# Performance work log

Hardware: AMD Instinct MI355X
Metric: run time of the kernel (lower is better)

The kernel has to match this reference:

```python
import math
import jax, jax.numpy as jnp
from jax import lax
import numpy as np

D_MODEL = 1024
BATCH = 32
SEQ = 2048
DEPTH = 2

HEAD_DIM = 64
A_HEADS = 6
IDX_HEADS = 8
IDX_DIM = 64
A_TOPK_MAX = 256
A_Q_BLOCK = 128
B_SLOTS = 4
B_PATTERNS = ((128, 1), (512, 4), (2048, 16))
B_GROUPS = 3
B_PAD = 2048
B_Q_BLOCK = 64
C_HEADS = 6
C_BLOCK = 256
C_TOPK = 3
C_Q_CHUNK = 32
N_BUCKETS = 32
MAX_DISTANCE = 2048
N_BIAS_HEADS = A_HEADS + B_GROUPS * B_SLOTS + C_HEADS
D_FF = 4 * D_MODEL
PLE_DIM = 256
N_BRANCH = 3
ALPHA = (2 * DEPTH) ** 0.25
BETA = (8 * DEPTH) ** -0.25
LN_EPS = 1e-5
NEG = -1e30

IN_WIDTHS = (
    A_HEADS * HEAD_DIM, HEAD_DIM, HEAD_DIM,
    IDX_HEADS * IDX_DIM, IDX_DIM, IDX_HEADS,
    B_GROUPS * B_SLOTS * HEAD_DIM, B_SLOTS * HEAD_DIM, B_SLOTS * HEAD_DIM,
    C_HEADS * HEAD_DIM, C_HEADS * HEAD_DIM, C_HEADS * HEAD_DIM,
)
D_IN = sum(IN_WIDTHS)
SPLIT_POINTS = tuple(int(c) for c in np.cumsum(IN_WIDTHS)[:-1])


def layer_norm(x, g, b):
    xf = x.astype(jnp.float32)
    mu = jnp.mean(xf, axis=-1, keepdims=True)
    var = jnp.mean(jnp.square(xf - mu), axis=-1, keepdims=True)
    return ((xf - mu) * lax.rsqrt(var + LN_EPS) * g + b).astype(x.dtype)


def rel_bucket(dist):
    n = jnp.maximum(dist, 0)
    max_exact = N_BUCKETS // 2
    nf = jnp.maximum(n, 1).astype(jnp.float32)
    large = max_exact + (jnp.log(nf / max_exact) / math.log(MAX_DISTANCE / max_exact)
                         * (N_BUCKETS - max_exact)).astype(jnp.int32)
    large = jnp.minimum(large, N_BUCKETS - 1)
    return jnp.where(n < max_exact, n, large)


def masked_softmax(logits, mask):
    return jax.nn.softmax(jnp.where(mask, logits.astype(jnp.float32), NEG), axis=-1)


def dsa_mixer(q, k, v, iq, ik, iw, bias_tab):
    bsz, s_len = q.shape[0], q.shape[1]
    topk = min(A_TOPK_MAX, s_len // 4)
    scale = HEAD_DIM ** -0.5
    iscale = IDX_DIM ** -0.5
    kpos = jnp.arange(s_len)
    qloc = jnp.arange(A_Q_BLOCK)

    def block(t0):
        qb = lax.dynamic_slice_in_dim(q, t0, A_Q_BLOCK, axis=1)
        iqb = lax.dynamic_slice_in_dim(iq, t0, A_Q_BLOCK, axis=1)
        iwb = lax.dynamic_slice_in_dim(iw, t0, A_Q_BLOCK, axis=1)
        tpos = t0 + qloc
        sc = jnp.einsum('bqhd,bsd->bqhs', iqb, ik) * iscale
        index = jnp.einsum('bqh,bqhs->bqs', iwb, jax.nn.relu(sc)).astype(jnp.float32)
        causal = kpos[None, :] <= tpos[:, None]
        index = jnp.where(causal[None], index, -jnp.inf)
        _, sel = lax.top_k(index, topk)
        ksel = jax.vmap(lambda kb, ib: kb[ib])(k, sel)
        vsel = jax.vmap(lambda vb, ib: vb[ib])(v, sel)
        dist = tpos[None, :, None] - sel
        bias = jnp.moveaxis(bias_tab[rel_bucket(dist)], -1, 2)
        logits = jnp.einsum('bqhd,bqkd->bqhk', qb, ksel).astype(jnp.float32) * scale + bias
        probs = masked_softmax(logits, (dist >= 0)[:, :, None, :])
        return jnp.einsum('bqhk,bqkd->bqhd', probs.astype(v.dtype), vsel)

    starts = jnp.arange(s_len // A_Q_BLOCK) * A_Q_BLOCK
    out = lax.map(block, starts)
    return jnp.moveaxis(out, 0, 1).reshape(bsz, s_len, A_HEADS * HEAD_DIM)


def dilated_mixer(q, k, v, bias_tab):
    bsz, s_len = q.shape[0], q.shape[1]
    scale = HEAD_DIM ** -0.5
    kp = jnp.pad(k, ((0, 0), (B_PAD, 0), (0, 0), (0, 0)))
    vp = jnp.pad(v, ((0, 0), (B_PAD, 0), (0, 0), (0, 0)))
    qloc = jnp.arange(B_Q_BLOCK)

    def block(t0):
        qb = lax.dynamic_slice_in_dim(q, t0, B_Q_BLOCK, axis=1)
        tpos = t0 + qloc
        maxes, denoms, outs = [], [], []
        for g, (win, dil) in enumerate(B_PATTERNS):
            offs = jnp.arange(win // dil + 1) * dil
            kc = lax.dynamic_slice_in_dim(kp, t0 + B_PAD - win, B_Q_BLOCK + win, axis=1)
            vc = lax.dynamic_slice_in_dim(vp, t0 + B_PAD - win, B_Q_BLOCK + win, axis=1)
            lidx = qloc[:, None] + win - offs[None, :]
            kg = kc[:, lidx]
            vg = vc[:, lidx]
            bias = bias_tab[rel_bucket(offs), g * B_SLOTS:(g + 1) * B_SLOTS].T
            logits = jnp.einsum('bqhd,bqjhd->bqhj', qb[:, :, g], kg).astype(jnp.float32) * scale + bias
            valid = (tpos[:, None] - offs[None, :]) >= 0
            logits = jnp.where(valid[None, :, None, :], logits, NEG)
            m = jnp.max(logits, axis=-1, keepdims=True)
            e = jnp.exp(logits - m)
            den = jnp.sum(e, axis=-1, keepdims=True)
            outs.append(jnp.einsum('bqhj,bqjhd->bqhd', (e / den).astype(v.dtype), vg))
            maxes.append(m)
            denoms.append(den)
        m_all = jnp.stack(maxes)
        wts = jnp.stack(denoms) * jnp.exp(m_all - jnp.max(m_all, axis=0, keepdims=True))
        wts = wts / jnp.sum(wts, axis=0, keepdims=True)
        return jnp.sum(wts.astype(v.dtype) * jnp.stack(outs), axis=0)

    starts = jnp.arange(s_len // B_Q_BLOCK) * B_Q_BLOCK
    out = lax.map(block, starts)
    return jnp.moveaxis(out, 0, 1).reshape(bsz, s_len, B_SLOTS * HEAD_DIM)


def moba_mixer(q, k, v, bias_tab):
    bsz, s_len, n_h, dh = q.shape
    scale = dh ** -0.5
    nblk = -(-s_len // C_BLOCK)
    pad = nblk * C_BLOCK - s_len
    kp = jnp.pad(k, ((0, 0), (0, pad), (0, 0), (0, 0)))
    vp = jnp.pad(v, ((0, 0), (0, pad), (0, 0), (0, 0)))
    kb = kp.reshape(bsz, nblk, C_BLOCK, n_h, dh)
    k_mean = jnp.mean(kb, axis=2)
    kbh = jnp.moveaxis(kb, 3, 1)
    vbh = jnp.moveaxis(vp.reshape(bsz, nblk, C_BLOCK, n_h, dh), 3, 1)
    ntop = min(C_TOPK, nblk)
    bi = jnp.arange(bsz)[:, None, None, None]
    hi = jnp.arange(n_h)[None, None, :, None]
    tab_h = bias_tab.T
    kin = jnp.arange(C_BLOCK)
    qloc = jnp.arange(C_Q_CHUNK)

    def chunk(t0):
        qc = lax.dynamic_slice_in_dim(q, t0, C_Q_CHUNK, axis=1)
        tpos = t0 + qloc
        cur = t0 // C_BLOCK
        gate = jnp.einsum('bqhd,bnhd->bqhn', qc, k_mean).astype(jnp.float32)
        gate = jnp.where(jnp.arange(nblk) < cur, gate, -jnp.inf)
        _, sel = lax.top_k(gate, ntop)
        ksel = kbh[bi, hi, sel]
        vsel = vbh[bi, hi, sel]
        dist_sel = tpos[None, :, None, None, None] - (sel[..., None] * C_BLOCK + kin)
        bias_sel = tab_h[hi[..., None], rel_bucket(dist_sel)]
        l_sel = jnp.einsum('bqhd,bqhnkd->bqhnk', qc, ksel).astype(jnp.float32) * scale + bias_sel
        valid_sel = jnp.broadcast_to((sel < cur)[..., None], l_sel.shape)
        kown = lax.dynamic_slice_in_dim(kp, cur * C_BLOCK, C_BLOCK, axis=1)
        vown = lax.dynamic_slice_in_dim(vp, cur * C_BLOCK, C_BLOCK, axis=1)
        dist_own = tpos[:, None] - (cur * C_BLOCK + kin)[None, :]
        bias_own = jnp.moveaxis(bias_tab[rel_bucket(dist_own)], -1, 1)[None]
        l_own = jnp.einsum('bqhd,bkhd->bqhk', qc, kown).astype(jnp.float32) * scale + bias_own
        valid_own = jnp.broadcast_to((dist_own >= 0)[None, :, None, :], l_own.shape)
        n_sel = ntop * C_BLOCK
        logits = jnp.concatenate([l_sel.reshape(bsz, C_Q_CHUNK, n_h, n_sel), l_own], axis=-1)
        mask = jnp.concatenate([valid_sel.reshape(bsz, C_Q_CHUNK, n_h, n_sel), valid_own], axis=-1)
        probs = masked_softmax(logits, mask).astype(v.dtype)
        p_sel = probs[..., :n_sel].reshape(bsz, C_Q_CHUNK, n_h, ntop, C_BLOCK)
        p_own = probs[..., n_sel:]
        return (jnp.einsum('bqhnk,bqhnkd->bqhd', p_sel, vsel)
                + jnp.einsum('bqhk,bkhd->bqhd', p_own, vown))

    starts = jnp.arange(s_len // C_Q_CHUNK) * C_Q_CHUNK
    out = lax.map(chunk, starts)
    return jnp.moveaxis(out, 0, 1).reshape(bsz, s_len, n_h * dh)


def setup_inputs(seed: int = 0) -> dict:
    key = jax.random.key(seed)
    ks = jax.random.split(key, 20)

    def nrm(k, shape, fan_in, gain=1.0):
        return jax.random.normal(k, shape, jnp.float32) * (gain * fan_in ** -0.5)

    def small(k, shape, s=0.02):
        return jax.random.normal(k, shape, jnp.float32) * s

    a_w = A_HEADS * HEAD_DIM
    b_w = B_SLOTS * HEAD_DIM
    c_w = C_HEADS * HEAD_DIM
    return {
        "x": jax.random.normal(ks[0], (BATCH, SEQ, D_MODEL), jnp.float32),
        "p": jax.random.normal(ks[1], (DEPTH, BATCH, SEQ, PLE_DIM), jnp.float32),
        "w_in": nrm(ks[2], (DEPTH, D_MODEL, D_IN), D_MODEL),
        "w_gate": nrm(ks[3], (DEPTH, D_MODEL, N_BRANCH * D_MODEL), D_MODEL),
        "w_br_a": nrm(ks[4], (DEPTH, a_w, D_MODEL), a_w, BETA),
        "w_br_b": nrm(ks[5], (DEPTH, b_w, D_MODEL), b_w, BETA),
        "w_br_c": nrm(ks[6], (DEPTH, c_w, D_MODEL), c_w, BETA),
        "w_out": nrm(ks[7], (DEPTH, D_MODEL, D_MODEL), D_MODEL, BETA),
        "ln1_g": 1.0 + small(ks[8], (DEPTH, D_MODEL)),
        "ln1_b": small(ks[9], (DEPTH, D_MODEL)),
        "w_up": nrm(ks[10], (DEPTH, D_MODEL, D_FF), D_MODEL, BETA),
        "w_down": nrm(ks[11], (DEPTH, D_FF, D_MODEL), D_FF, BETA),
        "w_ple_gate": nrm(ks[12], (DEPTH, D_MODEL, D_MODEL), D_MODEL),
        "w_ple": nrm(ks[13], (DEPTH, PLE_DIM, D_MODEL), PLE_DIM, BETA),
        "ln2_g": 1.0 + small(ks[14], (DEPTH, D_MODEL)),
        "ln2_b": small(ks[15], (DEPTH, D_MODEL)),
        "rel_bias": small(ks[16], (N_BUCKETS, N_BIAS_HEADS), 0.1),
    }


def reference(x, p, w_in, w_gate, w_br_a, w_br_b, w_br_c, w_out, ln1_g, ln1_b,
              w_up, w_down, w_ple_gate, w_ple, ln2_g, ln2_b, rel_bias):
    bsz, s_len, _ = x.shape
    bias_a = rel_bias[:, :A_HEADS]
    bias_b = rel_bias[:, A_HEADS:A_HEADS + B_GROUPS * B_SLOTS]
    bias_c = rel_bias[:, A_HEADS + B_GROUPS * B_SLOTS:]
    for i in range(DEPTH):
        proj = x @ w_in[i]
        aq, ak, av, iq, ik, iw, bq, bk, bv, cq, ck, cv = jnp.split(proj, SPLIT_POINTS, axis=-1)
        o_a = dsa_mixer(aq.reshape(bsz, s_len, A_HEADS, HEAD_DIM), ak, av,
                        iq.reshape(bsz, s_len, IDX_HEADS, IDX_DIM), ik, iw, bias_a)
        o_b = dilated_mixer(bq.reshape(bsz, s_len, B_GROUPS, B_SLOTS, HEAD_DIM),
                            bk.reshape(bsz, s_len, B_SLOTS, HEAD_DIM),
                            bv.reshape(bsz, s_len, B_SLOTS, HEAD_DIM), bias_b)
        o_c = moba_mixer(cq.reshape(bsz, s_len, C_HEADS, HEAD_DIM),
                         ck.reshape(bsz, s_len, C_HEADS, HEAD_DIM),
                         cv.reshape(bsz, s_len, C_HEADS, HEAD_DIM), bias_c)
        gates = jax.nn.sigmoid(x @ w_gate[i]).reshape(bsz, s_len, N_BRANCH, D_MODEL)
        merged = (gates[:, :, 0] * (o_a @ w_br_a[i])
                  + gates[:, :, 1] * (o_b @ w_br_b[i])
                  + gates[:, :, 2] * (o_c @ w_br_c[i]))
        x = layer_norm(ALPHA * x + merged @ w_out[i], ln1_g[i], ln1_b[i])
        h = jnp.square(jax.nn.relu(x @ w_up[i])) @ w_down[i]
        ple = jax.nn.sigmoid(x @ w_ple_gate[i]) * (p[i] @ w_ple[i])
        x = layer_norm(ALPHA * x + h + ple, ln2_g[i], ln2_b[i])
    return x
```

## Files before the change

### kernel.hip

```cpp
#include <hip/hip_runtime.h>
#include <hip/hip_cooperative_groups.h>
#include <cstdio>
namespace cg = cooperative_groups;

#define LAS __attribute__((address_space(3)))
#define DI __device__ __forceinline__
typedef unsigned short bf16_t;
typedef short bf16x8 __attribute__((ext_vector_type(8)));
typedef float f32x2 __attribute__((ext_vector_type(2)));
typedef float f32x4 __attribute__((ext_vector_type(4)));
typedef float f32x16 __attribute__((ext_vector_type(16)));
typedef unsigned u32x2 __attribute__((ext_vector_type(2)));
typedef unsigned u32x4 __attribute__((ext_vector_type(4)));
typedef __bf16 bf2_t __attribute__((ext_vector_type(2)));

constexpr int MTOK = 65536, SEQ = 2048, DM = 1024, NB = 32, DFF = 4096, PLE = 256;
constexpr int RM_LD = 2816;
constexpr int C_AQ = 0, C_AK = 384, C_IQ = 448, C_IK = 960, C_BQ = 1024, C_BK = 1792, C_CQ = 2048, C_CK = 2432;
constexpr int T_ROWS = 768;
constexpr int R_AV = 0, R_BV = 64, R_CV = 320, R_IW = 704;
constexpr int NWIN = 3584;
constexpr float ALPHA = 1.41421356237309515f;
constexpr float LOG2E = 1.44269504088896341f;
constexpr float SC2 = 0.125f * LOG2E;
constexpr float NEGF = -1e30f;
constexpr int LDS_BYTES = 131072 + 16;

constexpr size_t WO_IN = 0;
constexpr size_t WO_G = WO_IN + (size_t)NWIN * 1024;
constexpr size_t WO_BA = WO_G + (size_t)3072 * 1024;
constexpr size_t WO_BB = WO_BA + (size_t)1024 * 384;
constexpr size_t WO_BC = WO_BB + (size_t)1024 * 256;
constexpr size_t WO_OUT = WO_BC + (size_t)1024 * 384;
constexpr size_t WO_UP = WO_OUT + (size_t)1024 * 1024;
constexpr size_t WO_DN = WO_UP + (size_t)4096 * 1024;
constexpr size_t WO_PG = WO_DN + (size_t)1024 * 4096;
constexpr size_t WO_PL = WO_PG + (size_t)1024 * 1024;
constexpr size_t W_LAYER = WO_PL + (size_t)1024 * 256;

constexpr size_t WS_WB = 0;
constexpr size_t WS_LUT = WS_WB + 2 * W_LAYER * 2;
constexpr size_t WS_KMEAN = WS_LUT + (size_t)24 * 2048 * 4;
constexpr size_t WS_MASK = WS_KMEAN + (size_t)32 * 6 * 8 * 64 * 4;
constexpr size_t WS_XB = WS_MASK + (size_t)MTOK * 64 * 4;
constexpr size_t WS_PB = WS_XB + (size_t)MTOK * 1024 * 2;
constexpr size_t WS_OABC = WS_PB + (size_t)2 * MTOK * 256 * 2;
constexpr size_t WS_R1 = WS_OABC + (size_t)MTOK * 1024 * 2;
constexpr size_t WS_BAR = WS_R1 + (size_t)MTOK * 4096 * 2;
constexpr size_t WS_END = WS_BAR + (size_t)3456 * 4;

struct Args {
    const float* in[17];
    float* out;
    unsigned char* ws;
    int ph_lo, ph_hi;
};

DI unsigned short f2bf(float f) { unsigned u = __float_as_uint(f); u += 0x7FFFu + ((u >> 16) & 1u); return (unsigned short)(u >> 16); }
DI unsigned pk2(float lo, float hi) { f32x2 v = {lo, hi}; bf2_t b = __builtin_convertvector(v, bf2_t); return __builtin_bit_cast(unsigned, b); }
DI float bf_lo(unsigned w) { return __uint_as_float(w << 16); }
DI float bf_hi(unsigned w) { return __uint_as_float(w & 0xFFFF0000u); }
DI float bf2f(bf16_t b) { return __uint_as_float(((unsigned)b) << 16); }
DI float sigmoidf_(float x) { return __builtin_amdgcn_rcpf(1.0f + __expf(-x)); }
#define MFMA32(a, b, c) __builtin_amdgcn_mfma_f32_32x32x16_bf16((a), (b), (c), 0, 0, 0)

namespace pg8 {
constexpr int BM = 256, BK = 64, HALF = 128, HTB = HALF * BK * 2, NXCD = 8, WGM = 8;
DI int lds_byte(int r, int c) { const int st = (r >> 4) * 2 + (c >> 5), rr = r & 15, cc = c & 31, ob = rr * 64 + cc * 2; return st * 1024 + (ob ^ (((ob >> 9) & 1) << 5)); }
DI void stage_rc(int b, int& R, int& C) { const int st = b / 1024, sb = b % 1024, swz = sb ^ (((sb >> 9) & 1) << 5); R = (st >> 1) * 16 + swz / 64; C = (st & 1) * 32 + (swz % 64) / 2; }
DI int perm32(int rho) { const int n = rho >> 4, i = rho & 15; return 8 * (i >> 2) + 4 * n + (i & 3); }

struct Unit { int pm, pn; };
struct Gemm { const bf16_t* A; const bf16_t* Bt; int lda, ldb, K; };

struct StaticOrder {
    int nM, nN, nwg, G, c;
    DI void init(int nM_, int nN_, int G_, int c_) { nM = nM_; nN = nN_; nwg = nM * nN; G = G_; c = c_; }
    DI bool next(int i, Unit& u) const {
        const long L = (long)i * G + c; if (L >= nwg) return false;
        int wgid = (int)L; { const int q = nwg / NXCD, r = nwg % NXCD, xcd = wgid % NXCD, off = wgid / NXCD; wgid = (xcd < r ? xcd * (q + 1) : r * (q + 1) + (xcd - r) * q) + off; }
        const int nig = WGM * nN, gid = wgid / nig, fm = gid * WGM, gsz = (nM - fm) < WGM ? (nM - fm) : WGM;
        u.pm = fm + ((wgid % nig) % gsz); u.pn = (wgid % nig) / gsz; return true;
// ... 35 lines not shown
#pragma unroll
                for (int bj = 0; bj < 2; ++bj) { const f32x4 v0 = acc[ai][bj][m][0], v1 = acc[ai][bj][m][1];
                    const u32x4 ob = *(const u32x4*)(obr + row * 3072 + b * 1024 + col0 + bj * HALF);
                    bf16_t* mp = mg + row * 1024 + col0 + bj * HALF;
                    float r[8];
                    r[0] = sigmoidf_(v0[0]) * bf_lo(ob.x); r[1] = sigmoidf_(v0[1]) * bf_hi(ob.x); r[2] = sigmoidf_(v0[2]) * bf_lo(ob.y); r[3] = sigmoidf_(v0[3]) * bf_hi(ob.y);
                    r[4] = sigmoidf_(v1[0]) * bf_lo(ob.z); r[5] = sigmoidf_(v1[1]) * bf_hi(ob.z); r[6] = sigmoidf_(v1[2]) * bf_lo(ob.w); r[7] = sigmoidf_(v1[3]) * bf_hi(ob.w);
                    if (b > 0) { const u32x4 pm_ = *(const u32x4*)mp;
                        r[0] += bf_lo(pm_.x); r[1] += bf_hi(pm_.x); r[2] += bf_lo(pm_.y); r[3] += bf_hi(pm_.y); r[4] += bf_lo(pm_.z); r[5] += bf_hi(pm_.z); r[6] += bf_lo(pm_.w); r[7] += bf_hi(pm_.w); }
                    u32x4 w; w.x = pk2(r[0], r[1]); w.y = pk2(r[2], r[3]); w.z = pk2(r[4], r[5]); w.w = pk2(r[6], r[7]);
                    *(u32x4*)mp = w; } }
    }
};
struct EpiT1 {
    static constexpr bool PERM = true;
    bf16_t* T;
    DI void operator()(const f32x4 (&acc)[2][2][4][2], const Unit& u, int wr, int wc, int fr, int fq) const {
        const int row0 = u.pm * BM + wr * 64 + fr, col0 = u.pn * BM + wc * 32 + 8 * fq;
#pragma unroll
        for (int ai = 0; ai < 2; ++ai)
#pragma unroll
            for (int m = 0; m < 4; ++m) { const size_t row = (size_t)(row0 + ai * HALF + m * 16);
#pragma unroll
                for (int bj = 0; bj < 2; ++bj) { const f32x4 v0 = acc[ai][bj][m][0], v1 = acc[ai][bj][m][1];
                    bf16_t* tp = T + row * 1024 + col0 + bj * HALF;
                    const u32x4 ob = *(const u32x4*)tp;
                    float r[8];
                    r[0] = sigmoidf_(v0[0]) * bf_lo(ob.x); r[1] = sigmoidf_(v0[1]) * bf_hi(ob.x); r[2] = sigmoidf_(v0[2]) * bf_lo(ob.y); r[3] = sigmoidf_(v0[3]) * bf_hi(ob.y);
                    r[4] = sigmoidf_(v1[0]) * bf_lo(ob.z); r[5] = sigmoidf_(v1[1]) * bf_hi(ob.z); r[6] = sigmoidf_(v1[2]) * bf_lo(ob.w); r[7] = sigmoidf_(v1[3]) * bf_hi(ob.w);
                    u32x4 w; w.x = pk2(r[0], r[1]); w.y = pk2(r[2], r[3]); w.z = pk2(r[4], r[5]); w.w = pk2(r[6], r[7]);
                    *(u32x4*)tp = w; } }
    }
};
template <bool HAS_T> struct EpiRes {
    static constexpr bool PERM = false;
    const float* xin; float* y; const bf16_t* T;
    DI void operator()(const f32x4 (&acc)[2][2][4][2], const Unit& u, int wr, int wc, int fr, int fq) const {
        const int row0 = u.pm * BM + wr * 64 + fr, col0 = u.pn * BM + wc * 32 + 4 * fq;
#pragma unroll
        for (int ai = 0; ai < 2; ++ai)
#pragma unroll
            for (int m = 0; m < 4; ++m) { const size_t ro = (size_t)(row0 + ai * HALF + m * 16) * 1024 + col0;
#pragma unroll
                for (int bj = 0; bj < 2; ++bj)
#pragma unroll
                    for (int n = 0; n < 2; ++n) { const size_t o = ro + bj * HALF + n * 16;
                        const f32x4 xv = *(const f32x4*)(xin + o); f32x4 r = acc[ai][bj][m][n] + xv * ALPHA;
                        if (HAS_T) { const u32x2 tv = *(const u32x2*)(T + o); r[0] += bf_lo(tv.x); r[1] += bf_hi(tv.x); r[2] += bf_lo(tv.y); r[3] += bf_hi(tv.y); }
                        *(f32x4*)(y + o) = r; } }
    }
};

template <class Epi, class Sched>
DI void gemm_phase(LAS unsigned char* lds, const Gemm g, const Sched& S, const Epi& E, const int tid) {
    const int wid = __builtin_amdgcn_readfirstlane(tid >> 6), lane = tid & 63, wr = wid >> 2, wc = wid & 3, fr = lane & 15, fq = lane >> 4;
    const int K = g.K, nt = K / BK;
    unsigned voffA_, voffB_;
    { int R, C; stage_rc(tid * 16, R, C); const int Rb = Epi::PERM ? ((R & ~31) + perm32(R & 31)) : R;
      voffA_ = (unsigned)(R * g.lda + C) * 2u; voffB_ = (unsigned)(Rb * g.ldb + C) * 2u; }
    const size_t p64offA = (size_t)64 * g.lda * 2, p64offB = (size_t)64 * g.ldb * 2;
    const size_t kstep = (size_t)(BK * 2);
    const size_t hstepA = (size_t)HALF * g.lda * 2, hstepB = (size_t)HALF * g.ldb * 2;
    const size_t tstepA = 2 * hstepA, tstepB = 2 * hstepB;
    const unsigned ldsw = (unsigned)wid * 1024u;
    const int aoff = lds_byte(wr * 64 + fr, fq * 8), boff = lds_byte(wc * 32 + fr, fq * 8);
#define PG8_SA(b, h) (((b) * 2 + (h)) * HTB)
#define PG8_SB(b, h) ((4 + (b) * 2 + (h)) * HTB)
#define PG8_STAGE(bufoff, gbase, voff) do { _Pragma("unroll") for (int _i = 0; _i < 2; ++_i) \
        __builtin_amdgcn_global_load_lds((const unsigned*)((const char*)(gbase) + (size_t)_i * p64##voff + (v##voff##_)), (LAS unsigned*)(lds + (bufoff) + ldsw + _i * 8192), 16, 0, 0); } while (0)
#define PG8_LDA(dst, b, h) do { _Pragma("unroll") for (int m = 0; m < 4; ++m) _Pragma("unroll") for (int k = 0; k < 2; ++k) dst[m][k] = *(const LAS bf16x8*)(lds + PG8_SA(b, h) + aoff + m * 2048 + k * 1024); } while (0)
#define PG8_LDB(dst, b, h) do { _Pragma("unroll") for (int n = 0; n < 2; ++n) _Pragma("unroll") for (int k = 0; k < 2; ++k) dst[n][k] = *(const LAS bf16x8*)(lds + PG8_SB(b, h) + boff + n * 2048 + k * 1024); } while (0)
#define PG8_MMA(ai, bj, At, Bt) do { __builtin_amdgcn_s_setprio(1); _Pragma("unroll") for (int m = 0; m < 4; ++m) _Pragma("unroll") for (int n = 0; n < 2; ++n) _Pragma("unroll") for (int k = 0; k < 2; ++k) \
        acc[ai][bj][m][n] = __builtin_amdgcn_mfma_f32_16x16x32_bf16(Bt[n][k], At[m][k], acc[ai][bj][m][n], 0, 0, 0); __builtin_amdgcn_s_setprio(0); } while (0)
#define PG8_WAIT_V(n) asm volatile("s_waitcnt vmcnt(" #n ")" ::: "memory")
#define PG8_WAIT_L(n) asm volatile("s_waitcnt lgkmcnt(" #n ")" ::: "memory")
#define PG8_BAR __builtin_amdgcn_s_barrier()
#define PG8_SCHED __builtin_amdgcn_sched_barrier(0)
    Unit cur, nxt; int ui = 0;
    if (!S.next(0, cur)) return;
    f32x4 acc[2][2][4][2];
#pragma unroll
    for (int a = 0; a < 2; ++a)
// ... 105 lines not shown
    int large = 16 + (int)(logf((float)n / 16.0f) / 4.852030263919617f * 16.0f);
    return large < 31 ? large : 31;
}
DI void phase_convert(const Args& a, unsigned char* shm, const int tid) {
    bf16_t* wb = (bf16_t*)(a.ws + WS_WB);
    for (int l = 0; l < 2; ++l) {
        bf16_t* w = wb + (size_t)l * W_LAYER;
        convT(shm, a.in[2] + (size_t)l * 1024 * 3528, 1024, 3528, w + WO_IN, NWIN, 1, tid);
        convT(shm, a.in[3] + (size_t)l * 1024 * 3072, 1024, 3072, w + WO_G, 3072, 0, tid);
        convT(shm, a.in[4] + (size_t)l * 384 * 1024, 384, 1024, w + WO_BA, 1024, 0, tid);
        convT(shm, a.in[5] + (size_t)l * 256 * 1024, 256, 1024, w + WO_BB, 1024, 0, tid);
        convT(shm, a.in[6] + (size_t)l * 384 * 1024, 384, 1024, w + WO_BC, 1024, 0, tid);
        convT(shm, a.in[7] + (size_t)l * 1024 * 1024, 1024, 1024, w + WO_OUT, 1024, 0, tid);
        convT(shm, a.in[10] + (size_t)l * 1024 * 4096, 1024, 4096, w + WO_UP, 4096, 0, tid);
        convT(shm, a.in[11] + (size_t)l * 4096 * 1024, 4096, 1024, w + WO_DN, 1024, 0, tid);
        convT(shm, a.in[12] + (size_t)l * 1024 * 1024, 1024, 1024, w + WO_PG, 1024, 0, tid);
        convT(shm, a.in[13] + (size_t)l * 256 * 1024, 256, 1024, w + WO_PL, 1024, 0, tid);
    }
    conv_vec(a.in[0], (bf16_t*)(a.ws + WS_XB), (size_t)MTOK * 1024 / 8, tid);
    conv_vec(a.in[1], (bf16_t*)(a.ws + WS_PB), (size_t)2 * MTOK * 256 / 8, tid);
    float* lut = (float*)(a.ws + WS_LUT);
    const float* rb = a.in[16];
    for (int i = blockIdx.x * 512 + tid; i < 24 * 2048; i += gridDim.x * 512) {
        const int hd = i >> 11, d = i & 2047;
        lut[i] = rb[rel_bucket(d) * 24 + hd] * LOG2E;
    }
}

DI float wave_sum(float v) {
#pragma unroll
    for (int o = 32; o >= 1; o >>= 1) v += __shfl_xor(v, o);
    return v;
}
DI void phase_ln(float* y, bf16_t* xb, const float* g, const float* b, const int tid) {
    const int wid = tid >> 6, lane = tid & 63;
    f32x4 gv[4], bv[4];
#pragma unroll
    for (int k = 0; k < 4; ++k) { gv[k] = *(const f32x4*)(g + k * 256 + lane * 4); bv[k] = *(const f32x4*)(b + k * 256 + lane * 4); }
    for (int row = blockIdx.x * 8 + wid; row < MTOK; row += gridDim.x * 8) {
        float* yp = y + (size_t)row * 1024;
        f32x4 v[4]; float s = 0.f;
#pragma unroll
        for (int k = 0; k < 4; ++k) { v[k] = *(const f32x4*)(yp + k * 256 + lane * 4); s += v[k][0] + v[k][1] + v[k][2] + v[k][3]; }
        const float mean = wave_sum(s) * (1.0f / 1024.0f);
        float q = 0.f;
#pragma unroll
        for (int k = 0; k < 4; ++k) { v[k] = v[k] - mean; q += v[k][0] * v[k][0] + v[k][1] * v[k][1] + v[k][2] * v[k][2] + v[k][3] * v[k][3]; }
        const float var = wave_sum(q) * (1.0f / 1024.0f);
        const float rs = 1.0f / sqrtf(var + 1e-5f);
#pragma unroll
        for (int k = 0; k < 4; ++k) { const f32x4 o = v[k] * rs * gv[k] + bv[k];
            *(f32x4*)(yp + k * 256 + lane * 4) = o;
            u32x2 w; w.x = pk2(o[0], o[1]); w.y = pk2(o[2], o[3]);
            *(u32x2*)(xb + (size_t)row * 1024 + k * 256 + lane * 4) = w; }
    }
}

DI int pi_row(int r) { return (r & 3) | (((r >> 3) & 1) << 2) | (((r >> 2) & 1) << 3) | (r & 16); }
DI void task_rot(int tau, int& b, int& qt) { b = tau >> 6; qt = ((tau & 63) + 8 * (tau >> 8)) & 63; }
DI bool task_map(int k, int& b, int& qt) {
    if (gridDim.x == 256) { if (k >= 8) return false; const int xcd = blockIdx.x & 7, slot = blockIdx.x >> 3; b = xcd + 8 * (k >> 1); qt = (k & 1) ? 63 - slot : slot; return true; }
    const int tau = blockIdx.x + k * gridDim.x; if (tau >= 2048) return false; task_rot(tau, b, qt); return true;
}

DI void a1_task(unsigned char* shm, const bf16_t* prm, const bf16_t* prt, unsigned* mask, int b, int qt, const int tid) {
    const int wid = __builtin_amdgcn_readfirstlane(tid >> 6), lane = tid & 63, r = lane & 31, h = lane >> 5;
    const int t0 = qt * 32, tok0 = b * SEQ;
    unsigned* cnt = (unsigned*)(shm + 33280);
#pragma unroll
    for (int p = 0; p < 4; ++p) { const int c = tid + p * 512, row = c >> 6, ch = c & 63;
        *(u32x4*)(shm + row * 1040 + ch * 16) = *(const u32x4*)(prm + (size_t)(tok0 + t0 + row) * RM_LD + C_IQ + ch * 8); }
    cnt[tid] = 0u; cnt[tid + 512] = 0u;
    float* wqs = (float*)(shm + 33280 + 4096);
    if (tid < 256) wqs[tid] = bf2f(prt[(size_t)(R_IW + (tid >> 5)) * MTOK + tok0 + t0 + (tid & 31)]);
    __syncthreads();
    unsigned key[8][16];
    const bf16_t* kp = prm + (size_t)(tok0 + pi_row(r)) * RM_LD + C_IK + 8 * h;
#pragma unroll
    for (int jt = 0; jt < 8; ++jt) {
        const int kt = wid + 8 * jt;
        if (kt <= qt) {
            const int s0 = kt * 32;
            bf16x8 kf[4];
#pragma unroll
            for (int ks = 0; ks < 4; ++ks) kf[ks] = *(const bf16x8*)(kp + (size_t)s0 * RM_LD + 16 * ks);
            float idx[16];
#pragma unroll
            for (int i = 0; i < 16; ++i) idx[i] = 0.f;
#pragma unroll 1
            for (int hh = 0; hh < 8; ++hh) {
                f32x16 acc;
#pragma unroll
                for (int i = 0; i < 16; ++i) acc[i] = 0.f;
                const unsigned char* qb = shm + r * 1040 + hh * 128 + 16 * h;
#pragma unroll
                for (int ks = 0; ks < 4; ++ks) { const bf16x8 qf = *(const bf16x8*)(qb + 32 * ks); acc = MFMA32(kf[ks], qf, acc); }
                const float wv = wqs[hh * 32 + r];
#pragma unroll
                for (int i = 0; i < 16; ++i) idx[i] = fmaf(wv, fmaxf(acc[i], 0.f), idx[i]);
            }
#pragma unroll
            for (int i = 0; i < 16; ++i) {
                const int s = s0 + 16 * (i >> 3) + 8 * h + (i & 7);
                const unsigned u = __float_as_uint(idx[i] + 0.0f);
                const unsigned k = (u & 0x80000000u) ? ~u : (u | 0x80000000u);
                key[jt][i] = (s <= t0 + r) ? k : 0u;
            }
        } else {
#pragma unroll
            for (int i = 0; i < 16; ++i) key[jt][i] = 0u;
        }
    }
    unsigned T = 0u;
    for (int bit = 31; bit >= 0; --bit) {
        const unsigned cand = T | (1u << bit);
        int c = 0;
#pragma unroll
        for (int jt = 0; jt < 8; ++jt)
#pragma unroll
            for (int i = 0; i < 16; ++i) c += (key[jt][i] >= cand) ? 1 : 0;
        c += __shfl_xor(c, 32);
        if (h == 0 && c) atomicAdd(&cnt[(31 - bit) * 32 + r], (unsigned)c);
        __syncthreads();
        if (cnt[(31 - bit) * 32 + r] >= 256u) T = cand;
    }
    if (T < 1u) T = 1u;
#pragma unroll
    for (int jt = 0; jt < 8; ++jt) {
        const int kt = wid + 8 * jt;
        if (kt <= qt) {
            unsigned part = 0u;
#pragma unroll
            for (int i = 0; i < 16; ++i) part |= (key[jt][i] >= T ? 1u : 0u) << (16 * (i >> 3) + 8 * h + (i & 7));
            part |= (unsigned)__shfl_xor((int)part, 32);
            if (h == 0) mask[(size_t)(tok0 + t0 + r) * 64 + kt] = part;
        }
    }
    __syncthreads();
}
DI void phase_a1(const Args& a, unsigned char* shm, const int tid) {
    const bf16_t* prm = (const bf16_t*)(a.ws + WS_R1);
    const bf16_t* prt = prm + (size_t)MTOK * RM_LD;
    unsigned* mask = (unsigned*)(a.ws + WS_MASK);
    float* kmean = (float*)(a.ws + WS_KMEAN);
    for (int k = 0;; ++k) { int b, qt; if (!task_map(k, b, qt)) break; a1_task(shm, prm, prt, mask, b, qt, tid); }
    for (int j = 2048 + blockIdx.x; j < 2048 + 192; j += gridDim.x) {
        {
            const int id = (j - 2048) * 8 + (tid >> 6), lane = tid & 63;
            const int b = id / 48, hd = (id >> 3) % 6, n = id & 7;
            const bf16_t* p = prm + (size_t)(b * SEQ + n * 256) * RM_LD + C_CK + hd * 64 + lane;
            float s = 0.f;
            for (int t = 0; t < 256; ++t) s += bf2f(p[(size_t)t * RM_LD]);
            kmean[(size_t)((b * 6 + hd) * 8 + n) * 64 + lane] = s * (1.0f / 256.0f);
        }
    }
}

// ... 29 lines not shown
    for (int i = 0; i < 16; ++i) {
        const int ci = 16 * (i >> 3) + (i & 7);
        const int dist = d0 - ci;
        bool v;
        if (MODE == 0) v = ((W >> ci) & 1u) != 0u;
        else if (MODE == 1) v = ((unsigned)dist <= (unsigned)win) && ((dist & dmask) == 0);
        else if (MODE == 2) v = lane_sel;
        else v = dist >= 0;
        const float bias = UNI ? ubias : lut[dist & 2047];
        float s = fmaf(sx[i], SC2, bias);
        s = v ? s : NEGF;
        sv[i] = s; mx = fmaxf(mx, s);
    }
    mx = fmaxf(mx, __shfl_xor(mx, 32));
    const float mnew = fmaxf(st.m, mx);
    const float msafe = (mnew > -1e29f) ? mnew : 0.f;
    if (__ballot(mnew > st.m) != 0ull) {
        const float alpha = __builtin_amdgcn_exp2f(st.m - msafe);
        st.l *= alpha; st.m = mnew;
#pragma unroll
        for (int i = 0; i < 16; ++i) { st.o0[i] *= alpha; st.o1[i] *= alpha; }
    }
    float ps = 0.f; float p[16];
#pragma unroll
    for (int i = 0; i < 16; ++i) { const float e = __builtin_amdgcn_exp2f(sv[i] - msafe); p[i] = e; ps += e; }
    st.l += ps;
    u32x4 w0, w1;
    w0.x = pk2(p[0], p[1]); w0.y = pk2(p[2], p[3]); w0.z = pk2(p[4], p[5]); w0.w = pk2(p[6], p[7]);
    w1.x = pk2(p[8], p[9]); w1.y = pk2(p[10], p[11]); w1.z = pk2(p[12], p[13]); w1.w = pk2(p[14], p[15]);
    const bf16x8 pf0 = __builtin_bit_cast(bf16x8, w0), pf1 = __builtin_bit_cast(bf16x8, w1);
    st.o0 = MFMA32(vf[0][0], pf0, st.o0); st.o0 = MFMA32(vf[0][1], pf1, st.o0);
    st.o1 = MFMA32(vf[1][0], pf0, st.o1); st.o1 = MFMA32(vf[1][1], pf1, st.o1);
}
template <int MODE>
DI void attn_range(const AttnCtx& c, const bf16x8 (&qf)[4], int lo, int hi, int t0, int d00, AttnSt& st, const unsigned* maskrow, int h8, int win, int dmask, bool lane_sel) {
    if (lo > hi) return;
    attn_dma(c, lo);
    unsigned Wn = 0u;
    if (MODE == 0) Wn = maskrow[lo];
#pragma unroll 1
    for (int kt = lo; kt <= hi; ++kt) {
        asm volatile("s_waitcnt vmcnt(0)" ::: "memory");
        bf16x8 kf[4], vf[2][2];
#pragma unroll
        for (int ks = 0; ks < 4; ++ks) kf[ks] = *(const LAS bf16x8*)(c.wl + 8192 + c.kfo[ks]);
#pragma unroll
        for (int mt = 0; mt < 2; ++mt)
#pragma unroll
            for (int s = 0; s < 2; ++s) vf[mt][s] = *(const LAS bf16x8*)(c.wl + 12288 + c.vfo[mt][s]);
        const unsigned W = Wn >> h8;
        const int dlo = t0 - kt * 32 - 31;
        float ub = 0.f; bool uni = false;
        if (dlo >= 182) { const unsigned ua = __builtin_amdgcn_readfirstlane(__float_as_uint(c.lut[dlo])), ue = __builtin_amdgcn_readfirstlane(__float_as_uint(c.lut[dlo + 62])); uni = (ua == ue); ub = __uint_as_float(ua); }
        asm volatile("s_waitcnt lgkmcnt(0)" ::: "memory");
        if (kt < hi) { attn_dma(c, kt + 1); if (MODE == 0) Wn = maskrow[kt + 1]; }
        if (false) attn_compute<MODE, true>(qf, kf, vf, kt, d00, c.lut, ub, st, W, win, dmask, lane_sel);
        else attn_compute<MODE, false>(qf, kf, vf, kt, d00, c.lut, 0.f, st, W, win, dmask, lane_sel);
    }
}

DI void load_lut(float* lut, const float* glut, int col, int lane) {
    __builtin_amdgcn_fence(__ATOMIC_ACQ_REL, "wavefront");
#pragma unroll
    for (int k = 0; k < 8; ++k) *(f32x4*)(lut + k * 256 + lane * 4) = *(const f32x4*)(glut + (size_t)col * 2048 + k * 256 + lane * 4);
    __builtin_amdgcn_fence(__ATOMIC_ACQ_REL, "wavefront");
    __builtin_amdgcn_wave_barrier();
}

DI void attn_job(const Args& a, unsigned char* wsh, LAS unsigned char* wl, int type, int b, int qt, int hd, const int tid) {
    const int lane = tid & 63, r = lane & 31, h = lane >> 5;
    const bf16_t* prm = (const bf16_t*)(a.ws + WS_R1);
    const bf16_t* prt = prm + (size_t)MTOK * RM_LD;
    const float* glut = (const float*)(a.ws + WS_LUT);
    const unsigned* mask = (const unsigned*)(a.ws + WS_MASK);
    const float* kmean = (const float*)(a.ws + WS_KMEAN);
    bf16_t* oabc = (bf16_t*)(a.ws + WS_OABC);
    float* lut = (float*)wsh;
    const int t0 = qt * 32, tok0 = b * SEQ;
    const int d00 = t0 + r - 8 * h, h8 = 8 * h;
    const unsigned* maskrow = mask + (size_t)(tok0 + t0 + r) * 64;
    AttnCtx c; c.wl = wl; c.lut = lut;
#pragma unroll
    for (int j = 0; j < 4; ++j) {
        const int rk = 8 * j + (lane >> 3), ck = (lane & 7) ^ ((rk >> 1) & 7);
        c.koff[j] = (unsigned)(pi_row(rk) * RM_LD + ck * 8) * 2u;
        const int rv = 16 * j + (lane >> 2), cv = (lane & 3) ^ ((rv >> 2) & 3);
        c.voff[j] = (unsigned)(rv * MTOK + cv * 8) * 2u;
        c.kfo[j] = r * 128 + (((2 * j + h) ^ ((r >> 1) & 7)) * 16);
    }
// ... 135 lines not shown
        } else {
            XB_SPIN(xb_ld(&bar[XB_XGEN(b.x)]) == gen, bar);
            __builtin_amdgcn_fence(__ATOMIC_ACQUIRE, "agent");
            asm volatile("s_waitcnt vmcnt(0)" ::: "memory");
        }
    }
    __syncthreads();
}

__global__ void __launch_bounds__(512, 2) mega_fwd(Args a_) {
    extern __shared__ __attribute__((aligned(16))) unsigned char shm[];
    cg::grid_group grid = cg::this_grid();
    LAS unsigned char* lds = (LAS unsigned char*)shm;
    const int G = gridDim.x, c = blockIdx.x;
#ifndef PROBE_REP
#define PROBE_REP -2
#endif
    const int ph_lo = a_.ph_lo, ph_hi = a_.ph_hi;
    const int wave_id = __builtin_amdgcn_readfirstlane(threadIdx.x >> 6);
    XcdBarrier xbar;
    { volatile LAS unsigned* st = (volatile LAS unsigned*)(lds + 131072);
      if (threadIdx.x == 0) { st[0] = 0u; st[1] = 0u; }
      __syncthreads();
      xbar.bar = (unsigned*)(a_.ws + WS_BAR); xbar.x = xb_xcc_id(); xbar.st = st;
      if (threadIdx.x == 0) (void)xb_add(&xbar.bar[XB_XCNT(xbar.x)], 1u); }
    for (int phx = 2 * ph_lo; phx < 2 * ph_hi; ++phx) {
        const int ph = phx >> 1;
        if (phx & 1) { const bool rep = (PROBE_REP == -1) ? (ph == 0) : (ph > 0 && (ph - 1) % 9 == PROBE_REP); if (!rep) continue; }
        const Args& a = a_;
        int tid = wave_id * 64 + (int)__builtin_amdgcn_mbcnt_hi(~0u, __builtin_amdgcn_mbcnt_lo(~0u, 0u)); asm volatile("" : "+v"(tid));
        bf16_t* xb = (bf16_t*)(a.ws + WS_XB);
        bf16_t* r1 = (bf16_t*)(a.ws + WS_R1);
        bf16_t* oabc = (bf16_t*)(a.ws + WS_OABC);
        if (ph == 0) phase_convert(a, shm, tid);
        else {
            const int l = (ph - 1) / 9, sp = (ph - 1) % 9;
            const bf16_t* w = (const bf16_t*)(a.ws + WS_WB) + (size_t)l * W_LAYER;
            const float* xin = (l == 0) ? a.in[0] : a.out;
            if (sp == 0) {
                { pg8::Gemm g{xb, w + WO_IN, 1024, 1024, 1024}; pg8::StaticOrder S; S.init(256, 11, G, c); pg8::EpiBf16<0> E{r1, RM_LD}; pg8::gemm_phase(lds, g, S, E, tid); }
                { pg8::Gemm g{w + WO_IN + (size_t)RM_LD * 1024, xb, 1024, 1024, 1024}; pg8::StaticOrder S; S.init(3, 256, G, c); pg8::EpiBf16<0> E{r1 + (size_t)MTOK * RM_LD, MTOK}; pg8::gemm_phase(lds, g, S, E, tid); }
            } else if (sp == 1) phase_a1(a, shm, tid);
            else if (sp == 2) phase_attn(a, shm, tid);
            else if (sp == 3) {
                pg8::StaticOrder S; S.init(256, 4, G, c);
                { pg8::Gemm g{oabc, w + WO_BA, 1024, 384, 384}; pg8::EpiBf16<0> E{r1, 3072}; pg8::gemm_phase(lds, g, S, E, tid); }
                { pg8::Gemm g{oabc + 384, w + WO_BB, 1024, 256, 256}; pg8::EpiBf16<0> E{r1 + 1024, 3072}; pg8::gemm_phase(lds, g, S, E, tid); }
                { pg8::Gemm g{oabc + 640, w + WO_BC, 1024, 384, 384}; pg8::EpiBf16<0> E{r1 + 2048, 3072}; pg8::gemm_phase(lds, g, S, E, tid); }
                { pg8::Gemm g{xb, w + WO_G, 1024, 1024, 1024}; pg8::Order3 S3; S3.base = S; pg8::EpiGate E{r1, r1 + (size_t)MTOK * 3072}; pg8::gemm_phase(lds, g, S3, E, tid); }
            } else if (sp == 4) {
                pg8::Gemm g{r1 + (size_t)MTOK * 3072, w + WO_OUT, 1024, 1024, 1024}; pg8::StaticOrder S; S.init(256, 4, G, c);
                pg8::EpiRes<false> E{xin, a.out, nullptr}; pg8::gemm_phase(lds, g, S, E, tid);
            } else if (sp == 5) phase_ln(a.out, xb, a.in[8] + l * 1024, a.in[9] + l * 1024, tid);
            else if (sp == 6) {
                { pg8::Gemm g{xb, w + WO_UP, 1024, 1024, 1024}; pg8::StaticOrder S; S.init(256, 16, G, c); pg8::EpiBf16<1> E{r1, 4096}; pg8::gemm_phase(lds, g, S, E, tid); }
                pg8::StaticOrder S; S.init(256, 4, G, c);
                { pg8::Gemm g{(const bf16_t*)(a.ws + WS_PB) + (size_t)l * MTOK * 256, w + WO_PL, 256, 256, 256}; pg8::EpiBf16<0> E{oabc, 1024}; pg8::gemm_phase(lds, g, S, E, tid); }
                { pg8::Gemm g{xb, w + WO_PG, 1024, 1024, 1024}; pg8::EpiT1 E{oabc}; pg8::gemm_phase(lds, g, S, E, tid); }
            } else if (sp == 7) {
                pg8::Gemm g{r1, w + WO_DN, 4096, 4096, 4096}; pg8::StaticOrder S; S.init(256, 4, G, c);
                pg8::EpiRes<true> E{a.out, a.out, oabc}; pg8::gemm_phase(lds, g, S, E, tid);
            } else phase_ln(a.out, xb, a.in[14] + l * 1024, a.in[15] + l * 1024, tid);
        }
        if (phx + 1 < 2 * ph_hi) { if (ph == 0) grid.sync(); else xcd_barrier(xbar, tid); }
    }
}

#ifndef N_LAUNCH_MODE
#define N_LAUNCH_MODE 1
#endif
extern "C" void kernel_launch(void* const* d_in, const int* in_sizes, int n_in, void* d_out, int out_size, void* d_ws, size_t ws_size, hipStream_t stream) {
    static int grid = 0;
    if (grid == 0) {
        if (n_in != 17 || out_size != MTOK * DM || ws_size < WS_END) { fprintf(stderr, "kernel_launch: unexpected shapes (n_in %d out %d ws %zu need %zu)\n", n_in, out_size, ws_size, (size_t)WS_END); grid = -1; return; }
        int dev = 0, cus = 0, per_cu = 0;
        hipGetDevice(&dev);
        hipDeviceGetAttribute(&cus, hipDeviceAttributeMultiprocessorCount, dev);
        if (hipFuncSetAttribute((const void*)mega_fwd, hipFuncAttributeMaxDynamicSharedMemorySize, LDS_BYTES) != hipSuccess) { fprintf(stderr, "kernel_launch: hipFuncSetAttribute failed\n"); grid = -1; return; }
        hipOccupancyMaxActiveBlocksPerMultiprocessor(&per_cu, (const void*)mega_fwd, 512, LDS_BYTES);
        if (per_cu < 1) { fprintf(stderr, "kernel_launch: occupancy query says %d\n", per_cu); per_cu = 1; }
        (void)hipGetLastError();
        grid = cus * per_cu;
    }
    if (grid < 0) return;
    if (hipMemsetAsync((char*)d_ws + WS_BAR, 0, (size_t)3456 * 4, stream) != hipSuccess) { fprintf(stderr, "kernel_launch: memset of the barrier words failed\n"); return; }
    Args a{};
    for (int i = 0; i < 17; ++i) a.in[i] = (const float*)d_in[i];
    a.out = (float*)d_out; a.ws = (unsigned char*)d_ws;
#if N_LAUNCH_MODE == 0
    for (int ph = 0; ph < 19; ++ph) {
        a.ph_lo = ph; a.ph_hi = ph + 1;
        hipLaunchKernelGGL(mega_fwd, dim3(grid), dim3(512), LDS_BYTES, stream, a);
    }
#else
    a.ph_lo = 0; a.ph_hi = 19;
// ... 6 lines not shown
```

Measured before the change: 9.574 ms.

## Defer LayerNorm application into residual epilogues, prefetch indexer keys, early-exit top-k radix

Non-final LayerNorm phases now write only the bf16 activations plus per-row mean and rstd, skipping the fp32 output write. The following residual GEMM epilogue rebuilds the normalized fp32 input from the raw buffer and the stats, which removes one full fp32 activation write per LN. The indexer top-k now prefetches the next key tile, skips the radix threshold search when there are fewer candidates than needed, and exits the bit loop once exactly 256 keys are selected. Dilated attention with a nonzero dilation mask takes a new sparse compute path that only processes every fourth logit. This adds complexity and slightly different rounding order.

```diff
diff --git a/kernel.hip b/kernel.hip
--- a/kernel.hip
+++ b/kernel.hip
@@ -47,7 +47,8 @@
 constexpr size_t WS_OABC = WS_PB + (size_t)2 * MTOK * 256 * 2;
 constexpr size_t WS_R1 = WS_OABC + (size_t)MTOK * 1024 * 2;
 constexpr size_t WS_BAR = WS_R1 + (size_t)MTOK * 4096 * 2;
-constexpr size_t WS_END = WS_BAR + (size_t)3456 * 4;
+constexpr size_t WS_STATS = WS_BAR + (size_t)4096 * 4;
+constexpr size_t WS_END = WS_STATS + (size_t)MTOK * 2 * 4;
 
 struct Args {
     const float* in[17];
@@ -149,22 +150,30 @@
                     *(u32x4*)tp = w; } }
     }
 };
-template <bool HAS_T> struct EpiRes {
+template <bool HAS_T, bool LNX> struct EpiRes {
     static constexpr bool PERM = false;
-    const float* xin; float* y; const bf16_t* T;
+    const float* xin; float* y; const bf16_t* T; const float* stats; const float* lg; const float* lb;
     DI void operator()(const f32x4 (&acc)[2][2][4][2], const Unit& u, int wr, int wc, int fr, int fq) const {
         const int row0 = u.pm * BM + wr * 64 + fr, col0 = u.pn * BM + wc * 32 + 4 * fq;
 #pragma unroll
-        for (int ai = 0; ai < 2; ++ai)
-#pragma unroll
-            for (int m = 0; m < 4; ++m) { const size_t ro = (size_t)(row0 + ai * HALF + m * 16) * 1024 + col0;
-#pragma unroll
-                for (int bj = 0; bj < 2; ++bj)
-#pragma unroll
-                    for (int n = 0; n < 2; ++n) { const size_t o = ro + bj * HALF + n * 16;
-                        const f32x4 xv = *(const f32x4*)(xin + o); f32x4 r = acc[ai][bj][m][n] + xv * ALPHA;
+        for (int bj = 0; bj < 2; ++bj)
+#pragma unroll
+            for (int n = 0; n < 2; ++n) {
+                const int col = col0 + bj * HALF + n * 16;
+                f32x4 gv = {1.f, 1.f, 1.f, 1.f}, bv = {0.f, 0.f, 0.f, 0.f};
+                if (LNX) { gv = *(const f32x4*)(lg + col); bv = *(const f32x4*)(lb + col); }
+#pragma unroll
+                for (int ai = 0; ai < 2; ++ai)
+#pragma unroll
+                    for (int m = 0; m < 4; ++m) {
+                        const int row = row0 + ai * HALF + m * 16;
+                        const size_t o = (size_t)row * 1024 + col;
+                        f32x4 xv = *(const f32x4*)(xin + o);
+                        if (LNX) { const f32x2 sm = *(const f32x2*)(stats + 2 * (size_t)row); xv = (xv - sm[0]) * sm[1] * gv + bv; }
+                        f32x4 r = acc[ai][bj][m][n] + xv * ALPHA;
                         if (HAS_T) { const u32x2 tv = *(const u32x2*)(T + o); r[0] += bf_lo(tv.x); r[1] += bf_hi(tv.x); r[2] += bf_lo(tv.y); r[3] += bf_hi(tv.y); }
-                        *(f32x4*)(y + o) = r; } }
+                        *(f32x4*)(y + o) = r; }
+            }
     }
 };
 
@@ -336,7 +345,8 @@
     for (int o = 32; o >= 1; o >>= 1) v += __shfl_xor(v, o);
     return v;
 }
-DI void phase_ln(float* y, bf16_t* xb, const float* g, const float* b, const int tid) {
+template <bool FINAL>
+DI void phase_ln(float* y, bf16_t* xb, float* stats, const float* g, const float* b, const int tid) {
     const int wid = tid >> 6, lane = tid & 63;
     f32x4 gv[4], bv[4];
 #pragma unroll
@@ -352,11 +362,11 @@
         for (int k = 0; k < 4; ++k) { v[k] = v[k] - mean; q += v[k][0] * v[k][0] + v[k][1] * v[k][1] + v[k][2] * v[k][2] + v[k][3] * v[k][3]; }
         const float var = wave_sum(q) * (1.0f / 1024.0f);
         const float rs = 1.0f / sqrtf(var + 1e-5f);
+        if (!FINAL && lane == 0) { f32x2 sm = {mean, rs}; *(f32x2*)(stats + 2 * (size_t)row) = sm; }
 #pragma unroll
         for (int k = 0; k < 4; ++k) { const f32x4 o = v[k] * rs * gv[k] + bv[k];
-            *(f32x4*)(yp + k * 256 + lane * 4) = o;
-            u32x2 w; w.x = pk2(o[0], o[1]); w.y = pk2(o[2], o[3]);
-            *(u32x2*)(xb + (size_t)row * 1024 + k * 256 + lane * 4) = w; }
+            if (FINAL) *(f32x4*)(yp + k * 256 + lane * 4) = o;
+            else { u32x2 w; w.x = pk2(o[0], o[1]); w.y = pk2(o[2], o[3]); *(u32x2*)(xb + (size_t)row * 1024 + k * 256 + lane * 4) = w; } }
     }
 }
 
@@ -380,14 +390,22 @@
     __syncthreads();
     unsigned key[8][16];
     const bf16_t* kp = prm + (size_t)(tok0 + pi_row(r)) * RM_LD + C_IK + 8 * h;
+    bf16x8 kf[4];
+    if (wid <= qt) {
+#pragma unroll
+        for (int ks = 0; ks < 4; ++ks) kf[ks] = *(const bf16x8*)(kp + (size_t)(wid * 32) * RM_LD + 16 * ks);
+    }
 #pragma unroll
     for (int jt = 0; jt < 8; ++jt) {
         const int kt = wid + 8 * jt;
         if (kt <= qt) {
             const int s0 = kt * 32;
-            bf16x8 kf[4];
-#pragma unroll
-            for (int ks = 0; ks < 4; ++ks) kf[ks] = *(const bf16x8*)(kp + (size_t)s0 * RM_LD + 16 * ks);
+            bf16x8 kn[4];
+            const bool hn = (jt < 7) && (kt + 8 <= qt);
+            if (hn) {
+#pragma unroll
+                for (int ks = 0; ks < 4; ++ks) kn[ks] = *(const bf16x8*)(kp + (size_t)(s0 + 256) * RM_LD + 16 * ks);
+            }
             float idx[16];
 #pragma unroll
             for (int i = 0; i < 16; ++i) idx[i] = 0.f;
@@ -410,23 +428,36 @@
                 const unsigned k = (u & 0x80000000u) ? ~u : (u | 0x80000000u);
                 key[jt][i] = (s <= t0 + r) ? k : 0u;
             }
+            if (hn) {
+#pragma unroll
+                for (int ks = 0; ks < 4; ++ks) kf[ks] = kn[ks];
+            }
         } else {
 #pragma unroll
             for (int i = 0; i < 16; ++i) key[jt][i] = 0u;
         }
     }
     unsigned T = 0u;
-    for (int bit = 31; bit >= 0; --bit) {
-        const unsigned cand = T | (1u << bit);
-        int c = 0;
-#pragma unroll
-        for (int jt = 0; jt < 8; ++jt)
-#pragma unroll
-            for (int i = 0; i < 16; ++i) c += (key[jt][i] >= cand) ? 1 : 0;
-        c += __shfl_xor(c, 32);
-        if (h == 0 && c) atomicAdd(&cnt[(31 - bit) * 32 + r], (unsigned)c);
-        __syncthreads();
-        if (cnt[(31 - bit) * 32 + r] >= 256u) T = cand;
+    if (qt >= 8) {
+        const int nheld = (qt >= wid) ? ((qt - wid) >> 3) + 1 : 0;
+        bool done = false;
+        for (int bit = 31; bit >= 0; --bit) {
+            const unsigned cand = T | (1u << bit);
+            int c = 0;
+#pragma unroll
+            for (int jt = 0; jt < 8; ++jt) {
+                if (jt < nheld) {
+#pragma unroll
+                    for (int i = 0; i < 16; ++i) c += (key[jt][i] >= cand) ? 1 : 0;
+                }
+            }
+            c += __shfl_xor(c, 32);
+            if (h == 0 && c) atomicAdd(&cnt[(31 - bit) * 32 + r], (unsigned)c);
+            __syncthreads();
+            const unsigned tot = cnt[(31 - bit) * 32 + r];
+            if (!done) { if (tot >= 256u) T = cand; if (tot == 256u) done = true; }
+            if (__ballot(!done) == 0ull) break;
+        }
     }
     if (T < 1u) T = 1u;
 #pragma unroll
@@ -522,6 +553,49 @@
     st.o0 = MFMA32(vf[0][0], pf0, st.o0); st.o0 = MFMA32(vf[0][1], pf1, st.o0);
     st.o1 = MFMA32(vf[1][0], pf0, st.o1); st.o1 = MFMA32(vf[1][1], pf1, st.o1);
 }
+DI void attn_compute_sp4(const bf16x8 (&qf)[4], const bf16x8 (&kf)[4], const bf16x8 (&vf)[2][2], int kt, int d00, const float* lut, AttnSt& st, int win, int dmask) {
+    const int s0 = kt * 32;
+    f32x16 sx;
+#pragma unroll
+    for (int i = 0; i < 16; ++i) sx[i] = 0.f;
+#pragma unroll
+    for (int ks = 0; ks < 4; ++ks) sx = MFMA32(kf[ks], qf[ks], sx);
+    const int d0 = d00 - s0, e = d0 & 3;
+    const bool e0 = (e == 0), e1 = (e == 1), e2 = (e == 2);
+    float sv[4]; float mx = NEGF;
+#pragma unroll
+    for (int g = 0; g < 4; ++g) {
+        const float x = e0 ? sx[4 * g] : (e1 ? sx[4 * g + 1] : (e2 ? sx[4 * g + 2] : sx[4 * g + 3]));
+        const int dist = d0 - (16 * (g >> 1) + 4 * (g & 1)) - e;
+        const bool v = ((unsigned)dist <= (unsigned)win) && ((dist & dmask) == 0);
+        const float bias = lut[dist & 2047];
+        float sc = fmaf(x, SC2, bias);
+        sc = v ? sc : NEGF;
+        sv[g] = sc; mx = fmaxf(mx, sc);
+    }
+    mx = fmaxf(mx, __shfl_xor(mx, 32));
+    const float mnew = fmaxf(st.m, mx);
+    const float msafe = (mnew > -1e29f) ? mnew : 0.f;
+    if (__ballot(mnew > st.m) != 0ull) {
+        const float alpha = __builtin_amdgcn_exp2f(st.m - msafe);
+        st.l *= alpha; st.m = mnew;
+#pragma unroll
+        for (int i = 0; i < 16; ++i) { st.o0[i] *= alpha; st.o1[i] *= alpha; }
+    }
+    float ps = 0.f; float p[16];
+#pragma unroll
+    for (int g = 0; g < 4; ++g) {
+        const float pe = __builtin_amdgcn_exp2f(sv[g] - msafe); ps += pe;
+        p[4 * g] = e0 ? pe : 0.f; p[4 * g + 1] = e1 ? pe : 0.f; p[4 * g + 2] = e2 ? pe : 0.f; p[4 * g + 3] = (e == 3) ? pe : 0.f;
+    }
+    st.l += ps;
+    u32x4 w0, w1;
+    w0.x = pk2(p[0], p[1]); w0.y = pk2(p[2], p[3]); w0.z = pk2(p[4], p[5]); w0.w = pk2(p[6], p[7]);
+    w1.x = pk2(p[8], p[9]); w1.y = pk2(p[10], p[11]); w1.z = pk2(p[12], p[13]); w1.w = pk2(p[14], p[15]);
+    const bf16x8 pf0 = __builtin_bit_cast(bf16x8, w0), pf1 = __builtin_bit_cast(bf16x8, w1);
+    st.o0 = MFMA32(vf[0][0], pf0, st.o0); st.o0 = MFMA32(vf[0][1], pf1, st.o0);
+    st.o1 = MFMA32(vf[1][0], pf0, st.o1); st.o1 = MFMA32(vf[1][1], pf1, st.o1);
+}
 template <int MODE>
 DI void attn_range(const AttnCtx& c, const bf16x8 (&qf)[4], int lo, int hi, int t0, int d00, AttnSt& st, const unsigned* maskrow, int h8, int win, int dmask, bool lane_sel) {
     if (lo > hi) return;
@@ -544,7 +618,7 @@
         if (dlo >= 182) { const unsigned ua = __builtin_amdgcn_readfirstlane(__float_as_uint(c.lut[dlo])), ue = __builtin_amdgcn_readfirstlane(__float_as_uint(c.lut[dlo + 62])); uni = (ua == ue); ub = __uint_as_float(ua); }
         asm volatile("s_waitcnt lgkmcnt(0)" ::: "memory");
         if (kt < hi) { attn_dma(c, kt + 1); if (MODE == 0) Wn = maskrow[kt + 1]; }
-        if (false) attn_compute<MODE, true>(qf, kf, vf, kt, d00, c.lut, ub, st, W, win, dmask, lane_sel);
+        if (MODE == 1 && dmask != 0) attn_compute_sp4(qf, kf, vf, kt, d00, c.lut, st, win, dmask);
         else attn_compute<MODE, false>(qf, kf, vf, kt, d00, c.lut, 0.f, st, W, win, dmask, lane_sel);
     }
 }
@@ -746,6 +820,7 @@
         bf16_t* xb = (bf16_t*)(a.ws + WS_XB);
         bf16_t* r1 = (bf16_t*)(a.ws + WS_R1);
         bf16_t* oabc = (bf16_t*)(a.ws + WS_OABC);
+        float* stats = (float*)(a.ws + WS_STATS);
         if (ph == 0) phase_convert(a, shm, tid);
         else {
             const int l = (ph - 1) / 9, sp = (ph - 1) % 9;
@@ -764,8 +839,9 @@
                 { pg8::Gemm g{xb, w + WO_G, 1024, 1024, 1024}; pg8::Order3 S3; S3.base = S; pg8::EpiGate E{r1, r1 + (size_t)MTOK * 3072}; pg8::gemm_phase(lds, g, S3, E, tid); }
             } else if (sp == 4) {
                 pg8::Gemm g{r1 + (size_t)MTOK * 3072, w + WO_OUT, 1024, 1024, 1024}; pg8::StaticOrder S; S.init(256, 4, G, c);
-                pg8::EpiRes<false> E{xin, a.out, nullptr}; pg8::gemm_phase(lds, g, S, E, tid);
-            } else if (sp == 5) phase_ln(a.out, xb, a.in[8] + l * 1024, a.in[9] + l * 1024, tid);
+                if (l == 0) { pg8::EpiRes<false, false> E{xin, a.out, nullptr, nullptr, nullptr, nullptr}; pg8::gemm_phase(lds, g, S, E, tid); }
+                else { pg8::EpiRes<false, true> E{xin, a.out, nullptr, stats, a.in[14], a.in[15]}; pg8::gemm_phase(lds, g, S, E, tid); }
+            } else if (sp == 5) phase_ln<false>(a.out, xb, stats, a.in[8] + l * 1024, a.in[9] + l * 1024, tid);
             else if (sp == 6) {
                 { pg8::Gemm g{xb, w + WO_UP, 1024, 1024, 1024}; pg8::StaticOrder S; S.init(256, 16, G, c); pg8::EpiBf16<1> E{r1, 4096}; pg8::gemm_phase(lds, g, S, E, tid); }
                 pg8::StaticOrder S; S.init(256, 4, G, c);
@@ -773,8 +849,8 @@
                 { pg8::Gemm g{xb, w + WO_PG, 1024, 1024, 1024}; pg8::EpiT1 E{oabc}; pg8::gemm_phase(lds, g, S, E, tid); }
             } else if (sp == 7) {
                 pg8::Gemm g{r1, w + WO_DN, 4096, 4096, 4096}; pg8::StaticOrder S; S.init(256, 4, G, c);
-                pg8::EpiRes<true> E{a.out, a.out, oabc}; pg8::gemm_phase(lds, g, S, E, tid);
-            } else phase_ln(a.out, xb, a.in[14] + l * 1024, a.in[15] + l * 1024, tid);
+                pg8::EpiRes<true, true> E{a.out, a.out, oabc, stats, a.in[8] + l * 1024, a.in[9] + l * 1024}; pg8::gemm_phase(lds, g, S, E, tid);
+            } else { if (l == 0) phase_ln<false>(a.out, xb, stats, a.in[14], a.in[15], tid); else phase_ln<true>(a.out, xb, stats, a.in[14] + 1024, a.in[15] + 1024, tid); }
         }
         if (phx + 1 < 2 * ph_hi) { if (ph == 0) grid.sync(); else xcd_barrier(xbar, tid); }
     }
```

New measurement: 9.405 ms. No clear change (-1.8%).
